# Kernel optimization log

Measured on AMD Instinct MI355X. Metric: run time of the kernel, lower is better.

The kernel has to match this reference:

```python
"""Hybrid bidirectional encoder trunk: interleaved RWKV-7 time mixing (even layers) and
DeepSeek-V3-style multi-head latent attention (odd layers), each branch widened Mamba-style
with a SiLU gate of branch width. Pre-RMSNorm, plain residual adds, final RMSNorm.

Inputs:  x_prompt (BATCH, SEQ, D_MODEL), x_sample (DEC_BATCH, DEC_SEQ, D_MODEL), weights.
Outputs: (y_prompt (BATCH, SEQ, D_MODEL), y_sample (DEC_BATCH, DEC_SEQ, D_MODEL)).
"""
import jax, jax.numpy as jnp
from jax import lax

D_MODEL = 1024
BATCH = 8
SEQ = 2048
DEPTH = 4
DEC_BATCH = 2
DEC_SEQ = 16384

N_MIXERS = 2
EXPAND = 2
D_INNER = EXPAND * D_MODEL
N_RWKV_LAYERS = (DEPTH + N_MIXERS - 1) // N_MIXERS
N_MLA_LAYERS = DEPTH // N_MIXERS

RWKV_HEAD = 64
RWKV_HEADS = D_INNER // RWKV_HEAD
DECAY_LORA = 64
ICL_LORA = 64
LN_X_EPS = 64e-5
RWKV_COL_STREAMS = ((0, D_INNER), (2, D_INNER), (3, D_INNER), (5, D_INNER),
                    (1, 2 * DECAY_LORA), (4, 2 * ICL_LORA))
RWKV_IN_COLS = 4 * D_INNER + 2 * DECAY_LORA + 2 * ICL_LORA

MLA_HEADS = 16
QK_NOPE = 128
QK_ROPE = 64
V_HEAD = 128
QK_HEAD = QK_NOPE + QK_ROPE
Q_LORA = 384
KV_LORA = 256
ROPE_THETA = 10000.0
Q_BLOCK = 128
MLA_IN_COLS = Q_LORA + KV_LORA + QK_ROPE + D_INNER

NORM_EPS = 1e-6


def rmsnorm(x, g):
    xf = x.astype(jnp.float32)
    y = xf * lax.rsqrt(jnp.mean(xf * xf, axis=-1, keepdims=True) + NORM_EPS) * g.astype(jnp.float32)
    return y.astype(x.dtype)


def _wkv_step(S, inp):
    r, w, k, v, kk, b = inp
    sa = jnp.einsum('bhvk,bhk->bhv', S, -kk)
    S = S * w[:, :, None, :] + sa[..., None] * b[:, :, None, :] + v[..., None] * k[:, :, None, :]
    return S, jnp.einsum('bhvk,bhk->bhv', S, r)


def rwkv_mixer(h, mu, w_in, w0, w2, a0, a2, k_k, k_a, r_k, lnx_g, lnx_b, w_out):
    B, T, _ = h.shape
    prev = jnp.pad(h[:, :-1], ((0, 0), (1, 0), (0, 0)))
    nxt = jnp.pad(h[:, 1:], ((0, 0), (0, 1), (0, 0)))
    xx = 0.5 * (prev + nxt) - h
    mu_cols = jnp.concatenate(
        [jnp.broadcast_to(mu[s][:, None], (D_MODEL, wd)) for s, wd in RWKV_COL_STREAMS], axis=1)
    w_eff = jnp.concatenate([w_in, mu_cols * w_in], axis=0)
    proj = (jnp.concatenate([h, xx], axis=-1) @ w_eff).astype(jnp.float32)
    E = D_INNER
    r, k, v, g, wl, al = jnp.split(proj, [E, 2 * E, 3 * E, 4 * E, 4 * E + 2 * DECAY_LORA], axis=-1)
    wl = wl.reshape(B, T, 2, DECAY_LORA)
    al = al.reshape(B, T, 2, ICL_LORA)
    w_pre = w0.astype(jnp.float32) + jnp.einsum('btdl,dle->btde', jnp.tanh(wl), w2.astype(jnp.float32))
    decay = jnp.exp(-jnp.exp(-jax.nn.softplus(-w_pre) - 0.5))
    a = jax.nn.sigmoid(a0.astype(jnp.float32) + jnp.einsum('btdl,dle->btde', al, a2.astype(jnp.float32)))
    kk = (k * k_k).reshape(B, T, RWKV_HEADS, RWKV_HEAD)
    kk = kk / jnp.maximum(jnp.sqrt(jnp.sum(kk * kk, axis=-1, keepdims=True)), 1e-12)
    kk = kk.reshape(B, T, E)
    k_dir = k[:, :, None, :] * (1.0 + (a - 1.0) * k_a)
    b_dir = kk[:, :, None, :] * a

    def tm(z):
        return z.reshape(B, T, RWKV_HEADS, RWKV_HEAD).transpose(1, 0, 2, 3)

    r_t, v_t, kk_t = tm(r), tm(v), tm(kk)
    S0 = jnp.zeros((B, RWKV_HEADS, RWKV_HEAD, RWKV_HEAD), jnp.float32)
    _, y_f = lax.scan(_wkv_step, S0, (r_t, tm(decay[:, :, 0]), tm(k_dir[:, :, 0]), v_t, kk_t, tm(b_dir[:, :, 0])))
    _, y_b = lax.scan(_wkv_step, S0, (r_t, tm(decay[:, :, 1]), tm(k_dir[:, :, 1]), v_t, kk_t, tm(b_dir[:, :, 1])),
                      reverse=True)
    y = (y_f + y_b).transpose(1, 0, 2, 3)
    mean = jnp.mean(y, axis=-1, keepdims=True)
    var = jnp.mean(jnp.square(y - mean), axis=-1, keepdims=True)
    y = ((y - mean) * lax.rsqrt(var + LN_X_EPS)).reshape(B, T, E) * lnx_g + lnx_b
    rk = (r[:, :, None, :] * k_dir).reshape(B, T, 2, RWKV_HEADS, RWKV_HEAD) * r_k.astype(jnp.float32)
    bonus = jnp.sum(rk, axis=(2, 4))[..., None] * v.reshape(B, T, RWKV_HEADS, RWKV_HEAD)
    out = (y + bonus.reshape(B, T, E)) * jax.nn.silu(g)
    return (out @ w_out).astype(h.dtype)


def _rope(x, cos, sin):
    xf = x.astype(jnp.float32)
    x1, x2 = jnp.split(xf, 2, axis=-1)
    return jnp.concatenate([x1 * cos - x2 * sin, x2 * cos + x1 * sin], axis=-1).astype(x.dtype)


def mla_mixer(h, w_in, q_norm_g, kv_norm_g, w_uq, w_ukv, w_out):
    B, T, _ = h.shape
    proj = h @ w_in
    c_q, c_kv, k_pe, g = jnp.split(proj, [Q_LORA, Q_LORA + KV_LORA, Q_LORA + KV_LORA + QK_ROPE], axis=-1)
    q = (rmsnorm(c_q, q_norm_g) @ w_uq).reshape(B, T, MLA_HEADS, QK_HEAD)
    kv = (rmsnorm(c_kv, kv_norm_g) @ w_ukv).reshape(B, T, MLA_HEADS, QK_NOPE + V_HEAD)
    q_nope, q_pe = jnp.split(q, [QK_NOPE], axis=-1)
    k_nope, v = jnp.split(kv, [QK_NOPE], axis=-1)
    inv_freq = 1.0 / (ROPE_THETA ** (jnp.arange(0, QK_ROPE, 2, dtype=jnp.float32) / QK_ROPE))
    ang = jnp.arange(T, dtype=jnp.float32)[:, None] * inv_freq[None, :]
    cos, sin = jnp.cos(ang)[:, None, :], jnp.sin(ang)[:, None, :]
    q_pe = _rope(q_pe, cos, sin)
    k_pe = _rope(k_pe[:, :, None, :], cos, sin)
    q = jnp.concatenate([q_nope, q_pe], axis=-1) * (QK_HEAD ** -0.5)
    k = jnp.concatenate([k_nope, jnp.broadcast_to(k_pe, (B, T, MLA_HEADS, QK_ROPE))], axis=-1)
    nb = T // Q_BLOCK
    qb = q.reshape(B, nb, Q_BLOCK, MLA_HEADS, QK_HEAD).transpose(1, 0, 2, 3, 4)

    def attend(q_blk):
        s = jnp.einsum('bqhd,bkhd->bhqk', q_blk, k, preferred_element_type=jnp.float32)
        p = jax.nn.softmax(s, axis=-1).astype(v.dtype)
        return jnp.einsum('bhqk,bkhd->bqhd', p, v)

    o = lax.map(attend, qb)
    o = o.transpose(1, 0, 2, 3, 4).reshape(B, T, MLA_HEADS * V_HEAD)
    return ((o * jax.nn.silu(g)) @ w_out).astype(h.dtype)


def trunk(x, ln_g, final_g, rw_mu, rw_in, rw_w0, rw_w2, rw_a0, rw_a2, rw_kk, rw_ka, rw_rk,
          rw_lnx_g, rw_lnx_b, rw_out, ml_in, ml_qn, ml_kvn, ml_uq, ml_ukv, ml_out):
    for i in range(DEPTH):
        h = rmsnorm(x, ln_g[i])
        j = i // N_MIXERS
        if i % N_MIXERS == 0:
            x = x + rwkv_mixer(h, rw_mu[j], rw_in[j], rw_w0[j], rw_w2[j], rw_a0[j], rw_a2[j],
                               rw_kk[j], rw_ka[j], rw_rk[j], rw_lnx_g[j], rw_lnx_b[j], rw_out[j])
        else:
            x = x + mla_mixer(h, ml_in[j], ml_qn[j], ml_kvn[j], ml_uq[j], ml_ukv[j], ml_out[j])
    return rmsnorm(x, final_g)


def setup_inputs(seed: int = 0) -> dict:
    key = jax.random.key(seed)
    ks = jax.random.split(key, 24)
    f32 = jnp.float32

    def nrm(k, shape, s):
        return jax.random.normal(k, shape, f32) * s

    NA, NB, E = N_RWKV_LAYERS, N_MLA_LAYERS, D_INNER
    return {
        "x_prompt": nrm(ks[0], (BATCH, SEQ, D_MODEL), 1.0),
        "x_sample": nrm(ks[1], (DEC_BATCH, DEC_SEQ, D_MODEL), 1.0),
        "ln_g": 1.0 + nrm(ks[2], (DEPTH, D_MODEL), 0.02),
        "final_g": 1.0 + nrm(ks[3], (D_MODEL,), 0.02),
        "rw_mu": jax.random.uniform(ks[4], (NA, 6, D_MODEL), f32),
        "rw_in": nrm(ks[5], (NA, D_MODEL, RWKV_IN_COLS), D_MODEL ** -0.5),
        "rw_w0": jax.random.uniform(ks[6], (NA, 2, E), f32, minval=-6.5, maxval=-1.0),
        "rw_w2": nrm(ks[7], (NA, 2, DECAY_LORA, E), 0.1 * DECAY_LORA ** -0.5),
        "rw_a0": nrm(ks[8], (NA, 2, E), 0.1),
        "rw_a2": nrm(ks[9], (NA, 2, ICL_LORA, E), 0.5 * ICL_LORA ** -0.5),
        "rw_kk": 0.85 + nrm(ks[10], (NA, E), 0.05),
        "rw_ka": 1.0 + nrm(ks[11], (NA, E), 0.05),
        "rw_rk": nrm(ks[12], (NA, RWKV_HEADS, RWKV_HEAD), 0.05),
        "rw_lnx_g": 1.0 + nrm(ks[13], (NA, E), 0.02),
        "rw_lnx_b": nrm(ks[14], (NA, E), 0.02),
        "rw_out": nrm(ks[15], (NA, E, D_MODEL), E ** -0.5),
        "ml_in": nrm(ks[16], (NB, D_MODEL, MLA_IN_COLS), D_MODEL ** -0.5),
        "ml_qn": 1.0 + nrm(ks[17], (NB, Q_LORA), 0.02),
        "ml_kvn": 1.0 + nrm(ks[18], (NB, KV_LORA), 0.02),
        "ml_uq": nrm(ks[19], (NB, Q_LORA, MLA_HEADS * QK_HEAD), Q_LORA ** -0.5),
        "ml_ukv": nrm(ks[20], (NB, KV_LORA, MLA_HEADS * (QK_NOPE + V_HEAD)), KV_LORA ** -0.5),
        "ml_out": nrm(ks[21], (NB, E, D_MODEL), E ** -0.5),
    }


def reference(x_prompt, x_sample, ln_g, final_g, rw_mu, rw_in, rw_w0, rw_w2, rw_a0, rw_a2,
              rw_kk, rw_ka, rw_rk, rw_lnx_g, rw_lnx_b, rw_out, ml_in, ml_qn, ml_kvn, ml_uq,
              ml_ukv, ml_out):
    y_prompt = trunk(x_prompt, ln_g, final_g, rw_mu, rw_in, rw_w0, rw_w2, rw_a0, rw_a2, rw_kk, rw_ka,
                     rw_rk, rw_lnx_g, rw_lnx_b, rw_out, ml_in, ml_qn, ml_kvn, ml_uq, ml_ukv, ml_out)
    y_sample = trunk(x_sample, ln_g, final_g, rw_mu, rw_in, rw_w0, rw_w2, rw_a0, rw_a2, rw_kk, rw_ka,
                     rw_rk, rw_lnx_g, rw_lnx_b, rw_out, ml_in, ml_qn, ml_kvn, ml_uq, ml_ukv, ml_out)
    return (y_prompt, y_sample)
```

## Files before the change

kernel.hip:

```cpp
#include <hip/hip_runtime.h>
#include <hip/hip_bf16.h>
#include <hip/hip_cooperative_groups.h>
#include <cstdio>
namespace cg = cooperative_groups;

#ifndef REP_GEMM
#define REP_GEMM 1
#endif
#ifndef REP_ATTN
#define REP_ATTN 1
#endif
#ifndef REP_SCAN
#define REP_SCAN 1
#endif
#ifndef MEGA
#define MEGA 1
#endif

typedef unsigned short u16;
using bf16x8 = __attribute__((ext_vector_type(8))) short;
using s16x4  = __attribute__((ext_vector_type(4))) short;
using f32x16 = __attribute__((ext_vector_type(16))) float;
using f32x4  = __attribute__((ext_vector_type(4))) float;
using u32x4  = __attribute__((ext_vector_type(4))) unsigned;
// ... 130 lines not shown

DEV void convert_T(const float* __restrict__ src, u16* __restrict__ dst, int K, int N, int Npad, char* lds_) {
  float* lds = (float*)lds_;
  const int tid = ltid(), tk = K / 64, tn = Npad / 64;
  for (int t = blockIdx.x; t < tk * tn; t += gridDim.x) {
    const int k0 = (t % tk) * 64, n0 = (t / tk) * 64;
    __syncthreads();
#pragma unroll
    for (int i = 0; i < 2; ++i) {
      const int kr = (tid >> 4) + i * 32, c = (tid & 15) * 4;
      float4 v = make_float4(0.f, 0.f, 0.f, 0.f);
      if (n0 + c < N) v = *(const float4*)(src + (long)(k0 + kr) * N + n0 + c);
      lds[kr * 65 + c + 0] = v.x; lds[kr * 65 + c + 1] = v.y; lds[kr * 65 + c + 2] = v.z; lds[kr * 65 + c + 3] = v.w;
    }
    __syncthreads();
    const int n = tid >> 3, kc = (tid & 7) * 8;
    u32x4 w;
    w[0] = cvtpk(lds[(kc + 0) * 65 + n], lds[(kc + 1) * 65 + n]);
    w[1] = cvtpk(lds[(kc + 2) * 65 + n], lds[(kc + 3) * 65 + n]);
    w[2] = cvtpk(lds[(kc + 4) * 65 + n], lds[(kc + 5) * 65 + n]);
    w[3] = cvtpk(lds[(kc + 6) * 65 + n], lds[(kc + 7) * 65 + n]);
    *(u32x4*)(dst + (long)(n0 + n) * K + k0 + kc) = w;
  }
}

DEV void init_phase(const P& p, char* lds) {
  for (int j = 0; j < 2; ++j) {
    convert_T(p.rw_in  + (size_t)j * DM * RW_N, (u16*)(p.ws + O_WRWIN)  + (size_t)j * RW_N * DM, DM, RW_N, RW_N, lds);
    convert_T(p.rw_out + (size_t)j * EI * DM,   (u16*)(p.ws + O_WRWOUT) + (size_t)j * DM * EI,   EI, DM, DM, lds);
    convert_T(p.ml_in  + (size_t)j * DM * ML_N, (u16*)(p.ws + O_WMLIN)  + (size_t)j * ML_NP * DM, DM, ML_N, ML_NP, lds);
    convert_T(p.ml_uq  + (size_t)j * 384 * 3072, (u16*)(p.ws + O_WUQ)   + (size_t)j * 3072 * 384, 384, 3072, 3072, lds);
    convert_T(p.ml_ukv + (size_t)j * 256 * 4096, (u16*)(p.ws + O_WUKV)  + (size_t)j * 4096 * 256, 256, 4096, 4096, lds);
    convert_T(p.ml_out + (size_t)j * EI * DM,   (u16*)(p.ws + O_WMLOUT) + (size_t)j * DM * EI,   EI, DM, DM, lds);
  }
  float* ct = (float*)(p.ws + O_COS); float* st = (float*)(p.ws + O_SIN);
  const int tid_ = ltid();
  for (int i = blockIdx.x * 512 + tid_; i < 16384 * 32; i += gridDim.x * 512) {
    const int pos = i >> 5, j = i & 31;
    const float invf = 1.0f / powf(10000.0f, (float)(2 * j) / 64.0f);
    const float ang = (float)pos * invf;
    const double a = (double)ang;
    const double n = rint(a * 0.15915494309189535);
    const float r = (float)(a - n * 6.283185307179586);
    ct[i] = cosf(r); st[i] = sinf(r);
  }
}

DEV void rms_phase(const float* __restrict__ x, const float* __restrict__ g, u16* __restrict__ hout) {
  const int tid_ = ltid(); const int lane = tid_ & 63, wid = __builtin_amdgcn_readfirstlane(tid_ >> 6);
  for (int tok = blockIdx.x * 8 + wid; tok < GT; tok += gridDim.x * 8) {
    const float4* xr = (const float4*)(x + (size_t)tok * DM);
    float4 v[4]; float ss = 0.f;
#pragma unroll
    for (int i = 0; i < 4; ++i) { v[i] = xr[lane + i * 64]; ss += v[i].x * v[i].x + v[i].y * v[i].y + v[i].z * v[i].z + v[i].w * v[i].w; }
    ss = wsum(ss);
    const float sc = rsqrtf(ss * (1.f / DM) + 1e-6f);
#pragma unroll
    for (int i = 0; i < 4; ++i) {
      const float4 gg = ((const float4*)g)[lane + i * 64];
      u32x2 w; w[0] = cvtpk(v[i].x * sc * gg.x, v[i].y * sc * gg.y); w[1] = cvtpk(v[i].z * sc * gg.z, v[i].w * sc * gg.w);
      *(u32x2*)(hout + (size_t)tok * DM + (lane + i * 64) * 4) = w;
    }
  }
}

DEV void final_phase(float* __restrict__ x, const float* __restrict__ g) {
  const int tid_ = ltid(); const int lane = tid_ & 63, wid = __builtin_amdgcn_readfirstlane(tid_ >> 6);
  for (int tok = blockIdx.x * 8 + wid; tok < NTOK; tok += gridDim.x * 8) {
    float4* xr = (float4*)(x + (size_t)tok * DM);
    float4 v[4]; float ss = 0.f;
#pragma unroll
    for (int i = 0; i < 4; ++i) { v[i] = xr[lane + i * 64]; ss += v[i].x * v[i].x + v[i].y * v[i].y + v[i].z * v[i].z + v[i].w * v[i].w; }
    ss = wsum(ss);
    const float sc = rsqrtf(ss * (1.f / DM) + 1e-6f);
#pragma unroll
    for (int i = 0; i < 4; ++i) {
      const float4 gg = ((const float4*)g)[lane + i * 64];
      float4 ov = make_float4(v[i].x * sc * gg.x, v[i].y * sc * gg.y, v[i].z * sc * gg.z, v[i].w * sc * gg.w);
      xr[lane + i * 64] = ov;
    }
  }
}

#define GSWZ(row, c16) ((row) * 128 + ((((c16) ^ ((row) >> 1)) & 7) << 4))
constexpr int LOAD_PLAIN = 0, LOAD_LERP = 1;
constexpr int EPI_RWKV = 0, EPI_RES = 1, EPI_MLAIN = 2, EPI_BF16 = 3;
struct GemmP {
  const u16* A; int lda; const u16* Bt; int K; int NT;
  const float* mu;
  int T;
  u16* o0; u16* o1; u16* o2; u16* o3; u16* o4; u16* o5;
  int ldc;
  float* of; const float* xin; float* xout; int dry;
};

template <int LOAD, int EPI>
DEV void gemm_phase(const GemmP& g, char* lds) {
  const int tid = ltid(), wid = tid >> 6, lane = tid & 63, r32 = lane & 31, hi = lane >> 5;
  const int wm = wid >> 1, wn = wid & 1;
  char* sA = lds; char* sB = lds + 65536;
  const int nk = g.K / 64, ntiles = 64 * g.NT;
  const int c16 = tid & 7, rowb = tid >> 3;
  for (int t = blockIdx.x; t < ntiles; t += gridDim.x) {
    const int mt = t & 63, nt = t >> 6, m0 = mt * 256, n0 = nt * 128;
    f32x16 acc[2][2] = {};
    bf16x8 ra[4], rb[2];
    const float* mup = nullptr;
    if constexpr (LOAD == LOAD_LERP) {
      const int s = nt < 16 ? 0 : nt < 32 ? 2 : nt < 48 ? 3 : nt < 64 ? 5 : nt == 64 ? 1 : 4;
      mup = g.mu + s * DM;
    }
    auto gload = [&](int kt) {
      const int k0 = kt * 64 + c16 * 8;
#pragma unroll
      for (int i = 0; i < 4; ++i) {
        const int row = rowb + i * 64; const size_t tok = (size_t)(m0 + row);
        if constexpr (LOAD == LOAD_PLAIN) {
          ra[i] = *(const bf16x8*)(g.A + tok * g.lda + k0);
        } else {
          const int pos = (int)(tok % (size_t)g.T);
          const u32x4 c = *(const u32x4*)(g.A + tok * DM + k0);
          u32x4 pv = {0u, 0u, 0u, 0u}, nx = {0u, 0u, 0u, 0u};
          if (pos > 0) pv = *(const u32x4*)(g.A + (tok - 1) * DM + k0);
          if (pos < g.T - 1) nx = *(const u32x4*)(g.A + (tok + 1) * DM + k0);
          const float4 m0v = *(const float4*)(mup + k0), m1v = *(const float4*)(mup + k0 + 4);
          const float mu[8] = {m0v.x, m0v.y, m0v.z, m0v.w, m1v.x, m1v.y, m1v.z, m1v.w};
          u32x4 o;
#pragma unroll
          for (int e = 0; e < 4; ++e) {
            const float h0 = bflo(c[e]), h1 = bfhi(c[e]);
            const float x0 = 0.5f * (bflo(pv[e]) + bflo(nx[e])) - h0, x1 = 0.5f * (bfhi(pv[e]) + bfhi(nx[e])) - h1;
            o[e] = cvtpk(h0 + mu[2 * e] * x0, h1 + mu[2 * e + 1] * x1);
          }
          ra[i] = *(bf16x8*)&o;
        }
      }
#pragma unroll
      for (int i = 0; i < 2; ++i) {
        const int row = rowb + i * 64;
        rb[i] = *(const bf16x8*)(g.Bt + (size_t)(n0 + row) * g.K + k0);
      }
    };
    auto swrite = [&](int b) {
#pragma unroll
      for (int i = 0; i < 4; ++i) { const int row = rowb + i * 64; *(bf16x8*)(sA + b * 32768 + GSWZ(row, c16)) = ra[i]; }
#pragma unroll
      for (int i = 0; i < 2; ++i) { const int row = rowb + i * 64; *(bf16x8*)(sB + b * 16384 + GSWZ(row, c16)) = rb[i]; }
    };
    gload(0); swrite(0); __syncthreads();
    for (int kt = 0; kt < nk; ++kt) {
      const int b = kt & 1;
      if (kt + 1 < nk) gload(kt + 1);
      const char* a_ = sA + b * 32768; const char* b_ = sB + b * 16384;
#pragma unroll
      for (int ks = 0; ks < 4; ++ks) {
        bf16x8 af[2], bfr[2];
#pragma unroll
        for (int mi = 0; mi < 2; ++mi) { const int row = wm * 64 + mi * 32 + r32; af[mi] = *(const bf16x8*)(a_ + GSWZ(row, ks * 2 + hi)); }
#pragma unroll
        for (int ni = 0; ni < 2; ++ni) { const int row = wn * 64 + ni * 32 + r32; bfr[ni] = *(const bf16x8*)(b_ + GSWZ(row, ks * 2 + hi)); }
#pragma unroll
        for (int mi = 0; mi < 2; ++mi)
#pragma unroll
          for (int ni = 0; ni < 2; ++ni) acc[mi][ni] = __builtin_amdgcn_mfma_f32_32x32x16_bf16(af[mi], bfr[ni], acc[mi][ni], 0, 0, 0);
      }
      if (kt + 1 < nk) swrite(b ^ 1);
      __syncthreads();
    }
    if (!g.dry)
#pragma unroll
    for (int mi = 0; mi < 2; ++mi)
#pragma unroll
      for (int ni = 0; ni < 2; ++ni)
#pragma unroll
        for (int r = 0; r < 16; ++r) {
          const size_t m = (size_t)(m0 + wm * 64 + mi * 32 + crow(r, hi));
          const int nl = wn * 64 + ni * 32 + r32, n = n0 + nl;
          const float v = acc[mi][ni][r];
          if constexpr (EPI == EPI_RWKV) {
            if (nt < 64) {
              const int which = nt >> 4, col = (nt & 15) * 128 + nl;
              u16* dst = which == 0 ? g.o0 : which == 1 ? g.o1 : which == 2 ? g.o2 : g.o3;
              dst[m * EI + col] = f2bf(which == 3 ? siluf(v) : v);
            } else if (nt == 64) g.o4[m * 128 + nl] = f2bf(tanhf(v));
            else g.o5[m * 128 + nl] = f2bf(v);
          } else if constexpr (EPI == EPI_RES) {
            g.xout[m * DM + n] = g.xin[m * DM + n] + v;
          } else if constexpr (EPI == EPI_MLAIN) {
            if (n < 704) g.of[m * 704 + n] = v;
            else if (n < ML_N) g.o0[m * EI + (n - 704)] = f2bf(siluf(v));
          } else {
            g.o0[m * g.ldc + n] = f2bf(v);
          }
        }
  }
}

struct ScanP {
  const u16 *r, *k, *v, *twl, *al; u16 *yf, *yb; float* bonus;
  const float *w0, *w2, *a0, *a2, *kk, *ka, *rk;
  int nseq, T;
// ... 359 lines not shown
                       const float* __restrict__ ct, const float* __restrict__ st,
                       u16* __restrict__ cqn, u16* __restrict__ ckvn, u16* __restrict__ kpe, int T) {
  const int tid_ = ltid(); const int lane = tid_ & 63, wid = __builtin_amdgcn_readfirstlane(tid_ >> 6);
  for (int tok = blockIdx.x * 8 + wid; tok < GT; tok += gridDim.x * 8) {
    const float* row = cqkv + (size_t)tok * 704;
    float q[6], ss = 0.f;
#pragma unroll
    for (int i = 0; i < 6; ++i) { q[i] = row[lane + i * 64]; ss += q[i] * q[i]; }
    ss = wsum(ss); float sc = rsqrtf(ss * (1.f / 384.f) + 1e-6f);
#pragma unroll
    for (int i = 0; i < 6; ++i) cqn[(size_t)tok * 384 + lane + i * 64] = f2bf(q[i] * sc * qn[lane + i * 64]);
    float c[4]; ss = 0.f;
#pragma unroll
    for (int i = 0; i < 4; ++i) { c[i] = row[384 + lane + i * 64]; ss += c[i] * c[i]; }
    ss = wsum(ss); sc = rsqrtf(ss * (1.f / 256.f) + 1e-6f);
#pragma unroll
    for (int i = 0; i < 4; ++i) ckvn[(size_t)tok * 256 + lane + i * 64] = f2bf(c[i] * sc * kvn[lane + i * 64]);
    const float x = row[640 + lane];
    const float xo = __shfl_xor(x, 32, 64);
    const int pos = tok % T, j = lane & 31;
    const float cs = ct[pos * 32 + j], sn = st[pos * 32 + j];
    const float o = lane < 32 ? x * cs - xo * sn : x * cs + xo * sn;
    kpe[(size_t)tok * 64 + lane] = f2bf(o);
  }
}

constexpr int SHM_V = 16384, SHM_K = 16384, SHM_KP = 8192;
#define KSWZ(row, colB) ((row) * 256 + ((colB) ^ (((row) & 7) << 4)))
#define KPSWZ(row, colB) ((row) * 128 + ((colB) ^ (((row) & 7) << 4)))
constexpr float ATT_SCALE = 0.07216878364870322f;
DEV void partialSM(f32x16& p0, f32x16& p1, float& m_reg, float& mn, float& alpha) {
  constexpr float C = ATT_SCALE * 1.4426950408889634f;
  float pmax = p0[0];
#pragma unroll
  for (int r = 1; r < 16; ++r) pmax = fmaxf(pmax, p0[r]);
#pragma unroll
  for (int r = 0; r < 16; ++r) pmax = fmaxf(pmax, p1[r]);
  { auto rr = __builtin_amdgcn_permlane32_swap(__float_as_uint(pmax), __float_as_uint(pmax), false, false);
    pmax = fmaxf(__uint_as_float(rr[0]), __uint_as_float(rr[1])); }
  mn = fmaxf(m_reg, pmax); alpha = __builtin_amdgcn_exp2f((m_reg - mn) * C); m_reg = mn;
  const float mnC = -mn * C;
#pragma unroll
  for (int r = 0; r < 16; ++r) p0[r] = __builtin_amdgcn_exp2f(fmaf(p0[r], C, mnC));
#pragma unroll
  for (int r = 0; r < 16; ++r) p1[r] = __builtin_amdgcn_exp2f(fmaf(p1[r], C, mnC));
}
DEV void finishSM(f32x16& p0, f32x16& p1, float alpha, float& l_reg, bf16x8& pa0, bf16x8& pa1, bf16x8& pa2, bf16x8& pa3) {
  float ps = 0;
#pragma unroll
  for (int r = 0; r < 16; ++r) ps += p0[r];
#pragma unroll
  for (int r = 0; r < 16; ++r) ps += p1[r];
  { auto rr = __builtin_amdgcn_permlane32_swap(__float_as_uint(ps), __float_as_uint(ps), false, false);
    ps = __uint_as_float(rr[0]) + __uint_as_float(rr[1]); }
  l_reg = l_reg * alpha + ps;
#define PK4(PP, BASE, OUT) do { unsigned a0 = cvtpk(PP[BASE + 0], PP[BASE + 1]), a1 = cvtpk(PP[BASE + 2], PP[BASE + 3]);   \
    unsigned b0 = cvtpk(PP[BASE + 4], PP[BASE + 5]), b1 = cvtpk(PP[BASE + 6], PP[BASE + 7]);                              \
    auto r0 = __builtin_amdgcn_permlane32_swap(a0, b0, false, false); auto r1 = __builtin_amdgcn_permlane32_swap(a1, b1, false, false); \
    u32x4 w = {r0[0], r1[0], r0[1], r1[1]}; OUT = *reinterpret_cast<bf16x8*>(&w); } while (0)
  PK4(p0, 0, pa0); PK4(p0, 8, pa1); PK4(p1, 0, pa2); PK4(p1, 8, pa3);
#undef PK4
}
DEV int v_st(int k, int c) { const int kk = (k & ~0xC) | ((k & 4) << 1) | ((k & 8) >> 1); return ((kk >> 3) * 4 + (c >> 5)) * 512 + ((kk & 7) * 32 + (c & 31)) * 2; }
DEV int v_rd_base(int lane) { return ((lane & 3) << 3) | (((lane >> 2) & 3) << 6) | (((lane >> 4) & 1) << 5) | (((lane >> 5) & 1) << 8); }
constexpr int v_rd_off(int d0, int ks, int half) { return d0 * 512 + ks * 4096 + half * 2048; }
template <int OFF> DEV s16x4 tr_read(int vb) {
  s16x4 r; asm volatile("ds_read_b64_tr_b16 %0, %1 offset:%2" : "=&v"(r) : "v"(vb), "i"(OFF) : "memory"); return r;
}
template <int D0> DEV void pv_one(f32x16& od, int vb, bf16x8 pa0, bf16x8 pa1, bf16x8 pa2, bf16x8 pa3) {
  const s16x4 l0 = tr_read<v_rd_off(D0, 0, 0)>(vb), h0 = tr_read<v_rd_off(D0, 0, 1)>(vb), l1 = tr_read<v_rd_off(D0, 1, 0)>(vb), h1 = tr_read<v_rd_off(D0, 1, 1)>(vb);
  const s16x4 l2 = tr_read<v_rd_off(D0, 2, 0)>(vb), h2 = tr_read<v_rd_off(D0, 2, 1)>(vb), l3 = tr_read<v_rd_off(D0, 3, 0)>(vb), h3 = tr_read<v_rd_off(D0, 3, 1)>(vb);
  asm volatile("s_waitcnt lgkmcnt(0)" ::: "memory"); SBAR();
#define PK(L, H) (bf16x8){L[0], L[1], L[2], L[3], H[0], H[1], H[2], H[3]}
  od = __builtin_amdgcn_mfma_f32_32x32x16_bf16(pa0, PK(l0, h0), od, 0, 0, 0);
  od = __builtin_amdgcn_mfma_f32_32x32x16_bf16(pa1, PK(l1, h1), od, 0, 0, 0);
  od = __builtin_amdgcn_mfma_f32_32x32x16_bf16(pa2, PK(l2, h2), od, 0, 0, 0);
  od = __builtin_amdgcn_mfma_f32_32x32x16_bf16(pa3, PK(l3, h3), od, 0, 0, 0);
#undef PK
}

struct AttnP { const u16* q; const u16* kv; const u16* kpe; u16* sg; const float* ct; const float* st; int nseq, T; int dry; };
DEV void attn_phase(const AttnP& a, char* lds) {
  const int tid = ltid(), wid = tid >> 6, lane = tid & 63, r32 = lane & 31, hi = lane >> 5;
  char* V_lds = lds; char* K_lds = lds + 2 * SHM_V; char* KP_lds = lds + 2 * SHM_V + 2 * SHM_K;
  float* wsc = (float*)(lds + 2 * SHM_V + 2 * SHM_K + 2 * SHM_KP) + wid * 64; float* li_l = wsc; float* al_l = wsc + 32;
  const int nqb = a.T / 256, nitems = a.nseq * 16 * nqb, NT = a.T / 64;
  const int sr = tid >> 4, sc = (tid & 15) * 8, vst0 = v_st(sr, sc), vst1 = v_st(32 + sr, sc);
  const int pr = tid >> 3, pc = (tid & 7) * 8;
  const int vb0 = (int)(uintptr_t)V_lds + v_rd_base(lane);
  int kad[4], kpd[4];
#pragma unroll
  for (int q = 0; q < 4; ++q) { kad[q] = KSWZ(r32, q * 32 + hi * 16); kpd[q] = KPSWZ(r32, q * 32 + hi * 16); }
  for (int it = blockIdx.x; it < nitems; it += gridDim.x) {
    const int qb = it % nqb, h = (it / nqb) & 15, b = it / (nqb * 16);
    const size_t sbase = (size_t)b * a.T;
    const int pos = qb * 256 + wid * 32 + r32;
    bf16x8 qr[12];
    {
      const u16* Qw = a.q + (sbase + pos) * 3072 + h * 192 + hi * 8;
#pragma unroll
      for (int d0 = 0; d0 < 12; ++d0) qr[d0] = *(const bf16x8*)(Qw + d0 * 16);
#pragma unroll
      for (int dd = 0; dd < 2; ++dd) {
        const int j0 = dd * 16 + hi * 8;
        const float4 c0 = *(const float4*)(a.ct + pos * 32 + j0), c1 = *(const float4*)(a.ct + pos * 32 + j0 + 4);
        const float4 s0 = *(const float4*)(a.st + pos * 32 + j0), s1 = *(const float4*)(a.st + pos * 32 + j0 + 4);
        const float cs[8] = {c0.x, c0.y, c0.z, c0.w, c1.x, c1.y, c1.z, c1.w};
        const float sn[8] = {s0.x, s0.y, s0.z, s0.w, s1.x, s1.y, s1.z, s1.w};
        u32x4 x1 = *(u32x4*)&qr[8 + dd], x2 = *(u32x4*)&qr[10 + dd], y1, y2;
#pragma unroll
        for (int e = 0; e < 4; ++e) {
          const float a0 = bflo(x1[e]), a1 = bfhi(x1[e]), b0 = bflo(x2[e]), b1 = bfhi(x2[e]);
          y1[e] = cvtpk(a0 * cs[2 * e] - b0 * sn[2 * e], a1 * cs[2 * e + 1] - b1 * sn[2 * e + 1]);
          y2[e] = cvtpk(b0 * cs[2 * e] + a0 * sn[2 * e], b1 * cs[2 * e + 1] + a1 * sn[2 * e + 1]);
        }
        qr[8 + dd] = *(bf16x8*)&y1; qr[10 + dd] = *(bf16x8*)&y2;
      }
    }
    float m_reg = -1e30f, l_reg = 0.f; f32x16 o[4] = {};
    bf16x8 vs0, vs1, ks0, ks1, kp0;
    const u16* kvh = a.kv + sbase * 4096 + h * 256;
    const u16* kph = a.kpe + sbase * 64;
    const unsigned voff = (unsigned)(sr * 8192 + sc * 2), poff = (unsigned)(pr * 128 + pc * 2);
#define SLOAD(k0) do { const char* bK0 = (const char*)kvh + (size_t)(k0) * 8192; const char* bK1 = bK0 + 32 * 8192; const char* bP = (const char*)kph + (size_t)(k0) * 128; \
    vs0 = *(const bf16x8*)(bK0 + voff + 256); vs1 = *(const bf16x8*)(bK1 + voff + 256); \
    ks0 = *(const bf16x8*)(bK0 + voff); ks1 = *(const bf16x8*)(bK1 + voff); \
    kp0 = *(const bf16x8*)(bP + poff); } while (0)
#define SWRITE(bb) do { *(bf16x8*)(V_lds + (bb) * SHM_V + vst0) = vs0; *(bf16x8*)(V_lds + (bb) * SHM_V + vst1) = vs1; \
    *(bf16x8*)(K_lds + (bb) * SHM_K + KSWZ(sr, sc * 2)) = ks0; *(bf16x8*)(K_lds + (bb) * SHM_K + KSWZ(32 + sr, sc * 2)) = ks1; \
    *(bf16x8*)(KP_lds + (bb) * SHM_KP + KPSWZ(pr, pc * 2)) = kp0; } while (0)
    __syncthreads();
    SLOAD(0); SWRITE(0); __syncthreads();
    for (int j = 0; j < NT; ++j) {
      const int bb = j & 1;
      if (j + 1 < NT) SLOAD((j + 1) * 64);
      SBAR();
      f32x16 p0 = {}, p1 = {};
      {
        const char* Ks = K_lds + bb * SHM_K; const char* Kp = KP_lds + bb * SHM_KP;
#pragma unroll
        for (int d0 = 0; d0 < 8; ++d0) {
          const bf16x8 b0 = *(const bf16x8*)(Ks + kad[d0 & 3] + (d0 >> 2) * 128), b1 = *(const bf16x8*)(Ks + kad[d0 & 3] + (d0 >> 2) * 128 + 8192);
          p0 = __builtin_amdgcn_mfma_f32_32x32x16_bf16(b0, qr[d0], p0, 0, 0, 0);
          p1 = __builtin_amdgcn_mfma_f32_32x32x16_bf16(b1, qr[d0], p1, 0, 0, 0); }
#pragma unroll
        for (int d0 = 0; d0 < 4; ++d0) {
          const bf16x8 b0 = *(const bf16x8*)(Kp + kpd[d0]), b1 = *(const bf16x8*)(Kp + kpd[d0] + 4096);
          p0 = __builtin_amdgcn_mfma_f32_32x32x16_bf16(b0, qr[8 + d0], p0, 0, 0, 0);
          p1 = __builtin_amdgcn_mfma_f32_32x32x16_bf16(b1, qr[8 + d0], p1, 0, 0, 0); }
      }
      float mn, alpha;
      partialSM(p0, p1, m_reg, mn, alpha);
      if (__any(alpha < 1.f)) {
        if (hi == 0) al_l[r32] = alpha;
        lds_wait();
#pragma unroll
        for (int dd = 0; dd < 4; ++dd)
#pragma unroll
          for (int r = 0; r < 16; ++r) o[dd][r] *= al_l[crow(r, hi)];
      }
      bf16x8 pa0, pa1, pa2, pa3;
      finishSM(p0, p1, alpha, l_reg, pa0, pa1, pa2, pa3); SBAR();
      const int vb = vb0 + bb * SHM_V;
      pv_one<0>(o[0], vb, pa0, pa1, pa2, pa3); pv_one<1>(o[1], vb, pa0, pa1, pa2, pa3);
      pv_one<2>(o[2], vb, pa0, pa1, pa2, pa3); pv_one<3>(o[3], vb, pa0, pa1, pa2, pa3);
      if (j + 1 < NT) SWRITE(bb ^ 1);
      __syncthreads();
    }
#undef SLOAD
#undef SWRITE
    {
      int t2 = threadIdx.x; asm volatile("" : "+v"(t2));
      const int wid2 = t2 >> 6, r2 = t2 & 31, hi2 = (t2 >> 5) & 1;
      float* li2 = (float*)(lds + 2 * SHM_V + 2 * SHM_K + 2 * SHM_KP) + wid2 * 64;
      if (hi2 == 0) li2[r2] = l_reg;
      lds_wait();
      u16* Ow = a.sg + (sbase + qb * 256 + wid2 * 32) * EI + h * 128 + r2;
#pragma unroll
      for (int r = 0; r < 16; ++r) {
        const int orow = crow(r, hi2);
        const float rl = __builtin_amdgcn_rcpf(li2[orow]);
#pragma unroll
        for (int d0 = 0; d0 < 4; ++d0) {
          u16* pp = Ow + (size_t)orow * EI + d0 * 32;
          if (!a.dry) *pp = f2bf(o[d0][r] * rl * bf2f(*pp));
        }
      }
    }
  }
}

#if MEGA
#define GRID_SYNC() gsync(p, lds)
#else
#define GRID_SYNC() do {} while (0)
#endif
struct Grp { const float* xin0; float* xres; int nseq, T; };
DEV Grp get_group(const P& p, int g) {
  Grp r;
  r.xin0 = g == 0 ? p.x_prompt : p.x_sample + (size_t)(g - 1) * GT * DM;
  r.xres = p.out + (size_t)g * GT * DM;
  r.nseq = g == 0 ? 8 : 1; r.T = g == 0 ? 2048 : 16384;
  return r;
}
template <int LT, int ph>
DEV void run_phase(const P& p, int g, int layer, char* lds) {
  const Grp G = get_group(p, g);
  const int j = layer >> 1;
  const float* xin = layer == 0 ? G.xin0 : G.xres;
  size_t zoff = 0; asm volatile("" : "+s"(zoff));
  char* ws = p.ws + zoff;
  u16* hbuf = (u16*)(ws + O_HBUF);
  u16* sg = (u16*)(ws + O_SG);
  if constexpr (LT == 0) {
    u16 *rb = (u16*)(ws + O_RB), *kb = (u16*)(ws + O_KB), *vb = (u16*)(ws + O_VB), *yf = (u16*)(ws + O_YF), *yb = (u16*)(ws + O_YB);
    u16 *twl = (u16*)(ws + O_TWL), *al = (u16*)(ws + O_AL); float* bon = (float*)(ws + O_BON);
    if constexpr (ph == 0) rms_phase(xin, p.ln_g + layer * DM, hbuf);
    else if constexpr (ph == 1) {
      GemmP q{}; q.A = hbuf; q.lda = DM; q.Bt = (const u16*)(ws + O_WRWIN) + (size_t)j * RW_N * DM; q.K = DM; q.NT = 66;
      q.mu = p.rw_mu + (size_t)j * 6 * DM; q.T = G.T; q.o0 = rb; q.o1 = kb; q.o2 = vb; q.o3 = sg; q.o4 = twl; q.o5 = al;
      for (int rep = 1; rep < REP_GEMM; ++rep) { q.dry = (gridDim.x != 12345); gemm_phase<LOAD_LERP, EPI_RWKV>(q, lds); } q.dry = 0;
      gemm_phase<LOAD_LERP, EPI_RWKV>(q, lds);
    } else if constexpr (ph == 2) {
      ScanP s{}; s.r = rb; s.k = kb; s.v = vb; s.twl = twl; s.al = al; s.yf = yf; s.yb = yb; s.bonus = bon;
      s.w0 = p.rw_w0 + (size_t)j * 2 * EI; s.w2 = p.rw_w2 + (size_t)j * 2 * 64 * EI; s.a0 = p.rw_a0 + (size_t)j * 2 * EI; s.a2 = p.rw_a2 + (size_t)j * 2 * 64 * EI;
      s.kk = p.rw_kk + (size_t)j * EI; s.ka = p.rw_ka + (size_t)j * EI; s.rk = p.rw_rk + (size_t)j * EI; s.nseq = G.nseq; s.T = G.T;
      s.tbuf = (float*)hbuf;
      if (G.T > 2048) {
        s.nseg = 16;
        scan_phase(s, lds, 0); GRID_SYNC();
        scan_combine_phase(s, lds); GRID_SYNC();
        scan_phase(s, lds, 1);
      } else { s.nseg = 1; scan_phase(s, lds, 1); }
    } else if constexpr (ph == 3) post_phase(yf, yb, vb, sg, bon, p.rw_lnx_g + (size_t)j * EI, p.rw_lnx_b + (size_t)j * EI);
    else {
      GemmP q{}; q.A = yf; q.lda = EI; q.Bt = (const u16*)(ws + O_WRWOUT) + (size_t)j * DM * EI; q.K = EI; q.NT = 8; q.xin = xin; q.xout = G.xres;
      for (int rep = 1; rep < REP_GEMM; ++rep) { q.dry = (gridDim.x != 12345); gemm_phase<LOAD_PLAIN, EPI_RES>(q, lds); } q.dry = 0;
      gemm_phase<LOAD_PLAIN, EPI_RES>(q, lds);
    }
  } else {
    float* cqkv = (float*)(ws + O_CQKV); u16 *cqn = (u16*)(ws + O_CQN), *ckvn = (u16*)(ws + O_CKVN), *kpe = (u16*)(ws + O_KPE), *qq = (u16*)(ws + O_Q), *kv = (u16*)(ws + O_KV);
    const float* ct = (const float*)(ws + O_COS); const float* st = (const float*)(ws + O_SIN);
    if constexpr (ph == 0) rms_phase(xin, p.ln_g + layer * DM, hbuf);
    else if constexpr (ph == 1) {
      GemmP q{}; q.A = hbuf; q.lda = DM; q.Bt = (const u16*)(ws + O_WMLIN) + (size_t)j * ML_NP * DM; q.K = DM; q.NT = 22; q.of = cqkv; q.o0 = sg;
      for (int rep = 1; rep < REP_GEMM; ++rep) { q.dry = (gridDim.x != 12345); gemm_phase<LOAD_PLAIN, EPI_MLAIN>(q, lds); } q.dry = 0;
      gemm_phase<LOAD_PLAIN, EPI_MLAIN>(q, lds);
    } else if constexpr (ph == 2) mla_mid_phase(cqkv, p.ml_qn + j * 384, p.ml_kvn + j * 256, ct, st, cqn, ckvn, kpe, G.T);
    else if constexpr (ph == 3) {
      GemmP q{}; q.A = cqn; q.lda = 384; q.Bt = (const u16*)(ws + O_WUQ) + (size_t)j * 3072 * 384; q.K = 384; q.NT = 24; q.o0 = qq; q.ldc = 3072;
      for (int rep = 1; rep < REP_GEMM; ++rep) { q.dry = (gridDim.x != 12345); gemm_phase<LOAD_PLAIN, EPI_BF16>(q, lds); } q.dry = 0;
      gemm_phase<LOAD_PLAIN, EPI_BF16>(q, lds);
      GemmP r{}; r.A = ckvn; r.lda = 256; r.Bt = (const u16*)(ws + O_WUKV) + (size_t)j * 4096 * 256; r.K = 256; r.NT = 32; r.o0 = kv; r.ldc = 4096;
      for (int rep = 1; rep < REP_GEMM; ++rep) { r.dry = (gridDim.x != 12345); gemm_phase<LOAD_PLAIN, EPI_BF16>(r, lds); } r.dry = 0;
      gemm_phase<LOAD_PLAIN, EPI_BF16>(r, lds);
    } else if constexpr (ph == 4) {
      AttnP a{}; a.q = qq; a.kv = kv; a.kpe = kpe; a.sg = sg; a.ct = ct; a.st = st; a.nseq = G.nseq; a.T = G.T;
      for (int rep = 1; rep < REP_ATTN; ++rep) { a.dry = (gridDim.x != 12345); attn_phase(a, lds); } a.dry = 0;
      attn_phase(a, lds);
    } else {
      GemmP q{}; q.A = sg; q.lda = EI; q.Bt = (const u16*)(ws + O_WMLOUT) + (size_t)j * DM * EI; q.K = EI; q.NT = 8; q.xin = xin; q.xout = G.xres;
      for (int rep = 1; rep < REP_GEMM; ++rep) { q.dry = (gridDim.x != 12345); gemm_phase<LOAD_PLAIN, EPI_RES>(q, lds); } q.dry = 0;
      gemm_phase<LOAD_PLAIN, EPI_RES>(q, lds);
    }
  }
}


template <int LT, int PH>
__global__ __launch_bounds__(512) void k_phase(P p, int g, int layer) {
  extern __shared__ __attribute__((aligned(16))) char lds[];
  if constexpr (LT == 2) { if constexpr (PH == 0) init_phase(p, lds); else final_phase(p.out, p.final_g); }
  else run_phase<LT, PH>(p, g, layer, lds);
}

#if MEGA
__global__ __launch_bounds__(512) void k_mega(P p) {
  extern __shared__ __attribute__((aligned(16))) char lds[];
  cg::grid_group grid = cg::this_grid();
  {
    unsigned* bar = (unsigned*)(p.ws + O_BAR);
    if (blockIdx.x == 0) for (int i = threadIdx.x; i < XCD_BAR_WORDS; i += 512) bar[i] = 0u;
    if (threadIdx.x == 0) { volatile LAS unsigned* st = (volatile LAS unsigned*)(lds + SHM_BYTES - 16); st[0] = 0u; st[1] = 0u; }
  }
  init_phase(p, lds);
  grid.sync();
  if (threadIdx.x == 0) (void)xb_add(&((unsigned*)(p.ws + O_BAR))[XB_XCNT(xb_xcc_id())], 1u);
  for (int g = 0; g < 3; ++g)
    for (int layer = 0; layer < 4; ++layer) {
      if ((layer & 1) == 0) {
        run_phase<0, 0>(p, g, layer, lds); gsync(p, lds); run_phase<0, 1>(p, g, layer, lds); gsync(p, lds); run_phase<0, 2>(p, g, layer, lds); gsync(p, lds);
        run_phase<0, 3>(p, g, layer, lds); gsync(p, lds); run_phase<0, 4>(p, g, layer, lds); gsync(p, lds);
      } else {
        run_phase<1, 0>(p, g, layer, lds); gsync(p, lds); run_phase<1, 1>(p, g, layer, lds); gsync(p, lds); run_phase<1, 2>(p, g, layer, lds); gsync(p, lds);
        run_phase<1, 3>(p, g, layer, lds); gsync(p, lds); run_phase<1, 4>(p, g, layer, lds); gsync(p, lds); run_phase<1, 5>(p, g, layer, lds); gsync(p, lds);
      }
    }
  final_phase(p.out, p.final_g);
}
#endif

extern "C" void kernel_launch(void* const* d_in, const int* in_sizes, int n_in, void* d_out, int out_size, void* d_ws, size_t ws_size, hipStream_t stream) {
  if (n_in != 22 || ws_size < WS_NEED) { fprintf(stderr, "kernel_launch: bad args n_in %d ws %zu need %zu\n", n_in, ws_size, WS_NEED); return; }
  P p{};
// ... 31 lines not shown
```

Measured before the change: 28.60 ms.

## Precompute RWKV token-shift lerp inputs and stagger PV across wave groups in attention

Adds a separate lerp phase that writes four token-shifted, mu-mixed bf16 copies of the normed input into a scratch buffer. The main RWKV input GEMM then reads these with plain loads instead of recomputing the three-row lerp inside every tile's load loop, and the lerp path is kept only for the two LoRA column tiles. Separately, the MLA attention now uses a triple-buffered V tile in LDS so the upper four waves can run their PV MFMAs one iteration late, overlapping with the other waves' QK and softmax work. The cost is an extra grid sync, four full-size activation writes and reads, and more LDS for the third V buffer.

After: 27.88 ms. 1.03x faster.

```diff
diff --git a/kernel.hip b/kernel.hip
--- a/kernel.hip
+++ b/kernel.hip
@@ -236,6 +236,38 @@
   }
 }
 
+
+DEV void lerp_phase(const u16* __restrict__ h, const float* __restrict__ mu, u16* __restrict__ out, int T) {
+  const int tid_ = ltid(); const int lane = tid_ & 63, wid = __builtin_amdgcn_readfirstlane(tid_ >> 6);
+  for (int tok = blockIdx.x * 8 + wid; tok < GT; tok += gridDim.x * 8) {
+    const int pos = tok % T;
+#pragma unroll
+    for (int half = 0; half < 2; ++half) {
+      const int c0 = half * 512 + lane * 8;
+      const u32x4 c = *(const u32x4*)(h + (size_t)tok * DM + c0);
+      u32x4 pv = {0u, 0u, 0u, 0u}, nx = {0u, 0u, 0u, 0u};
+      if (pos > 0) pv = *(const u32x4*)(h + (size_t)(tok - 1) * DM + c0);
+      if (pos < T - 1) nx = *(const u32x4*)(h + (size_t)(tok + 1) * DM + c0);
+      float hh[8], xx[8];
+#pragma unroll
+      for (int e = 0; e < 4; ++e) {
+        hh[2 * e] = bflo(c[e]); hh[2 * e + 1] = bfhi(c[e]);
+        xx[2 * e] = 0.5f * (bflo(pv[e]) + bflo(nx[e])) - hh[2 * e]; xx[2 * e + 1] = 0.5f * (bfhi(pv[e]) + bfhi(nx[e])) - hh[2 * e + 1];
+      }
+#pragma unroll
+      for (int st = 0; st < 4; ++st) {
+        const int mi = st == 0 ? 0 : st == 1 ? 2 : st == 2 ? 3 : 5;
+        const float4 m0v = *(const float4*)(mu + mi * DM + c0), m1v = *(const float4*)(mu + mi * DM + c0 + 4);
+        const float m[8] = {m0v.x, m0v.y, m0v.z, m0v.w, m1v.x, m1v.y, m1v.z, m1v.w};
+        u32x4 o;
+#pragma unroll
+        for (int e = 0; e < 4; ++e) o[e] = cvtpk(hh[2 * e] + m[2 * e] * xx[2 * e], hh[2 * e + 1] + m[2 * e + 1] * xx[2 * e + 1]);
+        *(u32x4*)(out + (size_t)st * GT * DM + (size_t)tok * DM + c0) = o;
+      }
+    }
+  }
+}
+
 #define GSWZ(row, c16) ((row) * 128 + ((((c16) ^ ((row) >> 1)) & 7) << 4))
 constexpr int LOAD_PLAIN = 0, LOAD_LERP = 1;
 constexpr int EPI_RWKV = 0, EPI_RES = 1, EPI_MLAIN = 2, EPI_BF16 = 3;
@@ -246,6 +278,7 @@
   u16* o0; u16* o1; u16* o2; u16* o3; u16* o4; u16* o5;
   int ldc;
   float* of; const float* xin; float* xout; int dry;
+  int nt0; size_t astride;
 };
 
 template <int LOAD, int EPI>
@@ -256,7 +289,8 @@
   const int nk = g.K / 64, ntiles = 64 * g.NT;
   const int c16 = tid & 7, rowb = tid >> 3;
   for (int t = blockIdx.x; t < ntiles; t += gridDim.x) {
-    const int mt = t & 63, nt = t >> 6, m0 = mt * 256, n0 = nt * 128;
+    const int mt = t & 63, nt = g.nt0 + (t >> 6), m0 = mt * 256, n0 = nt * 128;
+    const u16* Ab = g.A + (size_t)(nt >> 4) * g.astride;
     f32x16 acc[2][2] = {};
     bf16x8 ra[4], rb[2];
     const float* mup = nullptr;
@@ -270,7 +304,7 @@
       for (int i = 0; i < 4; ++i) {
         const int row = rowb + i * 64; const size_t tok = (size_t)(m0 + row);
         if constexpr (LOAD == LOAD_PLAIN) {
-          ra[i] = *(const bf16x8*)(g.A + tok * g.lda + k0);
+          ra[i] = *(const bf16x8*)(Ab + tok * g.lda + k0);
         } else {
           const int pos = (int)(tok % (size_t)g.T);
           const u32x4 c = *(const u32x4*)(g.A + tok * DM + k0);
@@ -796,8 +830,8 @@
 struct AttnP { const u16* q; const u16* kv; const u16* kpe; u16* sg; const float* ct; const float* st; int nseq, T; int dry; };
 DEV void attn_phase(const AttnP& a, char* lds) {
   const int tid = ltid(), wid = tid >> 6, lane = tid & 63, r32 = lane & 31, hi = lane >> 5;
-  char* V_lds = lds; char* K_lds = lds + 2 * SHM_V; char* KP_lds = lds + 2 * SHM_V + 2 * SHM_K;
-  float* wsc = (float*)(lds + 2 * SHM_V + 2 * SHM_K + 2 * SHM_KP) + wid * 64; float* li_l = wsc; float* al_l = wsc + 32;
+  char* V_lds = lds; char* K_lds = lds + 3 * SHM_V; char* KP_lds = lds + 3 * SHM_V + 2 * SHM_K;
+  float* wsc = (float*)(lds + 3 * SHM_V + 2 * SHM_K + 2 * SHM_KP) + wid * 64; float* li_l = wsc; float* al_l = wsc + 32;
   const int nqb = a.T / 256, nitems = a.nseq * 16 * nqb, NT = a.T / 64;
   const int sr = tid >> 4, sc = (tid & 15) * 8, vst0 = v_st(sr, sc), vst1 = v_st(32 + sr, sc);
   const int pr = tid >> 3, pc = (tid & 7) * 8;
@@ -840,15 +874,22 @@
     vs0 = *(const bf16x8*)(bK0 + voff + 256); vs1 = *(const bf16x8*)(bK1 + voff + 256); \
     ks0 = *(const bf16x8*)(bK0 + voff); ks1 = *(const bf16x8*)(bK1 + voff); \
     kp0 = *(const bf16x8*)(bP + poff); } while (0)
-#define SWRITE(bb) do { *(bf16x8*)(V_lds + (bb) * SHM_V + vst0) = vs0; *(bf16x8*)(V_lds + (bb) * SHM_V + vst1) = vs1; \
+#define SWRITE(bb, vbuf) do { *(bf16x8*)(V_lds + (vbuf) * SHM_V + vst0) = vs0; *(bf16x8*)(V_lds + (vbuf) * SHM_V + vst1) = vs1; \
     *(bf16x8*)(K_lds + (bb) * SHM_K + KSWZ(sr, sc * 2)) = ks0; *(bf16x8*)(K_lds + (bb) * SHM_K + KSWZ(32 + sr, sc * 2)) = ks1; \
     *(bf16x8*)(KP_lds + (bb) * SHM_KP + KPSWZ(pr, pc * 2)) = kp0; } while (0)
     __syncthreads();
-    SLOAD(0); SWRITE(0); __syncthreads();
+    SLOAD(0); SWRITE(0, 0); __syncthreads();
+    const bool grpB = wid >= 4;
+    bf16x8 pa0, pa1, pa2, pa3;
+    int vcur = 0, vprev = 2;
+#define PV_ALL(vbuf) do { const int vb_ = vb0 + (vbuf) * SHM_V; \
+      pv_one<0>(o[0], vb_, pa0, pa1, pa2, pa3); pv_one<1>(o[1], vb_, pa0, pa1, pa2, pa3); \
+      pv_one<2>(o[2], vb_, pa0, pa1, pa2, pa3); pv_one<3>(o[3], vb_, pa0, pa1, pa2, pa3); } while (0)
     for (int j = 0; j < NT; ++j) {
       const int bb = j & 1;
       if (j + 1 < NT) SLOAD((j + 1) * 64);
       SBAR();
+      if (grpB && j > 0) PV_ALL(vprev);
       f32x16 p0 = {}, p1 = {};
       {
         const char* Ks = K_lds + bb * SHM_K; const char* Kp = KP_lds + bb * SHM_KP;
@@ -873,20 +914,21 @@
 #pragma unroll
           for (int r = 0; r < 16; ++r) o[dd][r] *= al_l[crow(r, hi)];
       }
-      bf16x8 pa0, pa1, pa2, pa3;
       finishSM(p0, p1, alpha, l_reg, pa0, pa1, pa2, pa3); SBAR();
-      const int vb = vb0 + bb * SHM_V;
-      pv_one<0>(o[0], vb, pa0, pa1, pa2, pa3); pv_one<1>(o[1], vb, pa0, pa1, pa2, pa3);
-      pv_one<2>(o[2], vb, pa0, pa1, pa2, pa3); pv_one<3>(o[3], vb, pa0, pa1, pa2, pa3);
-      if (j + 1 < NT) SWRITE(bb ^ 1);
+      if (!grpB) PV_ALL(vcur);
+      const int vnext = vcur == 2 ? 0 : vcur + 1;
+      if (j + 1 < NT) SWRITE(bb ^ 1, vnext);
+      vprev = vcur; vcur = vnext;
       __syncthreads();
     }
+    if (grpB) PV_ALL(vprev);
+#undef PV_ALL
 #undef SLOAD
 #undef SWRITE
     {
       int t2 = threadIdx.x; asm volatile("" : "+v"(t2));
       const int wid2 = t2 >> 6, r2 = t2 & 31, hi2 = (t2 >> 5) & 1;
-      float* li2 = (float*)(lds + 2 * SHM_V + 2 * SHM_K + 2 * SHM_KP) + wid2 * 64;
+      float* li2 = (float*)(lds + 3 * SHM_V + 2 * SHM_K + 2 * SHM_KP) + wid2 * 64;
       if (hi2 == 0) li2[r2] = l_reg;
       lds_wait();
       u16* Ow = a.sg + (sbase + qb * 256 + wid2 * 32) * EI + h * 128 + r2;
@@ -933,7 +975,10 @@
     else if constexpr (ph == 1) {
       GemmP q{}; q.A = hbuf; q.lda = DM; q.Bt = (const u16*)(ws + O_WRWIN) + (size_t)j * RW_N * DM; q.K = DM; q.NT = 66;
       q.mu = p.rw_mu + (size_t)j * 6 * DM; q.T = G.T; q.o0 = rb; q.o1 = kb; q.o2 = vb; q.o3 = sg; q.o4 = twl; q.o5 = al;
-      for (int rep = 1; rep < REP_GEMM; ++rep) { q.dry = (gridDim.x != 12345); gemm_phase<LOAD_LERP, EPI_RWKV>(q, lds); } q.dry = 0;
+      lerp_phase(hbuf, q.mu, yf, G.T); GRID_SYNC();
+      GemmP w = q; w.A = yf; w.astride = (size_t)GT * DM; w.NT = 64; w.nt0 = 0;
+      gemm_phase<LOAD_PLAIN, EPI_RWKV>(w, lds);
+      q.NT = 2; q.nt0 = 64;
       gemm_phase<LOAD_LERP, EPI_RWKV>(q, lds);
     } else if constexpr (ph == 2) {
       ScanP s{}; s.r = rb; s.k = kb; s.v = vb; s.twl = twl; s.al = al; s.yf = yf; s.yb = yb; s.bonus = bon;
```
